# Kernel optimization log

Measured on AMD Instinct MI355X. Metric: run time of the kernel, lower is better.

The kernel has to match this reference:

```python
import jax, jax.numpy as jnp
from jax import lax

D_MODEL = 2048
BATCH = 2
SEQ = 4096
DEPTH = 1

MLA_HEADS = 8
MLA_Q_RANK = 512
MLA_KV_RANK = 512
MLA_NOPE = 128
MLA_ROPE = 64
MLA_V = 128
ROPE_THETA = 10000.0
FOX_HEADS = 8
FOX_HEAD_DIM = 128
MIX_WIDTH = MLA_HEADS * MLA_V + FOX_HEADS * FOX_HEAD_DIM
Q_BLOCK = 128
OFF_CQ = 0
OFF_CKV = OFF_CQ + MLA_Q_RANK
OFF_KR = OFF_CKV + MLA_KV_RANK
OFF_FQ = OFF_KR + MLA_ROPE
OFF_FK = OFF_FQ + FOX_HEADS * FOX_HEAD_DIM
OFF_FV = OFF_FK + FOX_HEADS * FOX_HEAD_DIM
OFF_FF = OFF_FV + FOX_HEADS * FOX_HEAD_DIM
IN_WIDTH = OFF_FF + FOX_HEADS
PEER_HEADS = 8
PEER_NKEYS = 128
PEER_EXPERTS = PEER_NKEYS * PEER_NKEYS
PEER_KEY_DIM = 128
PEER_TOPK = 16
PEER_TOKEN_BLOCK = 128
PLE_DIM = 256
ALPHA = (2 * DEPTH) ** 0.25
BETA = (8 * DEPTH) ** -0.25
NORM_EPS = 1e-6
NEG_INF = -1e30


def layer_norm(x, g, b):
    xf = x.astype(jnp.float32)
    mu = jnp.mean(xf, axis=-1, keepdims=True)
    var = jnp.mean(jnp.square(xf - mu), axis=-1, keepdims=True)
    y = (xf - mu) * lax.rsqrt(var + NORM_EPS)
    return (y * g.astype(jnp.float32) + b.astype(jnp.float32)).astype(x.dtype)


def rms_norm(x, g):
    xf = x.astype(jnp.float32)
    y = xf * lax.rsqrt(jnp.mean(jnp.square(xf), axis=-1, keepdims=True) + NORM_EPS)
    return (y * g.astype(jnp.float32)).astype(x.dtype)


def rope(x, cos, sin):
    half = x.shape[-1] // 2
    x1, x2 = x[..., :half], x[..., half:]
    cos = cos.astype(x.dtype)
    sin = sin.astype(x.dtype)
    return jnp.concatenate([x1 * cos - x2 * sin, x1 * sin + x2 * cos], axis=-1)


def to_blocks(t):
    b, s = t.shape[0], t.shape[1]
    return jnp.swapaxes(t.reshape((b, s // Q_BLOCK, Q_BLOCK) + t.shape[2:]), 0, 1)


def from_blocks(t):
    t = jnp.swapaxes(t, 0, 1)
    return t.reshape((t.shape[0], t.shape[1] * t.shape[2]) + t.shape[3:])


def causal_mask(start, seq):
    q_idx = start + jnp.arange(Q_BLOCK)
    k_idx = jnp.arange(seq)
    return k_idx[None, :] <= q_idx[:, None]


def mla_attention(q_nope, q_rope, k_nope, k_rope, v):
    seq = q_nope.shape[1]
    scale = (MLA_NOPE + MLA_ROPE) ** -0.5
    starts = jnp.arange(seq // Q_BLOCK) * Q_BLOCK

    def one_block(args):
        qn, qr, start = args
        s = (jnp.einsum('bqhd,bkhd->bhqk', qn, k_nope, preferred_element_type=jnp.float32)
             + jnp.einsum('bqhr,bkr->bhqk', qr, k_rope, preferred_element_type=jnp.float32)) * scale
        s = jnp.where(causal_mask(start, seq), s, NEG_INF)
        pr = jax.nn.softmax(s, axis=-1).astype(v.dtype)
        return jnp.einsum('bhqk,bkhd->bqhd', pr, v)

    out = lax.map(one_block, (to_blocks(q_nope), to_blocks(q_rope), starts))
    return from_blocks(out)


def fox_attention(q, k, v, cum_log_f):
    seq = q.shape[1]
    scale = FOX_HEAD_DIM ** -0.5
    starts = jnp.arange(seq // Q_BLOCK) * Q_BLOCK
    f_k = jnp.transpose(cum_log_f, (0, 2, 1))

    def one_block(args):
        qb, fq, start = args
        s = jnp.einsum('bqhd,bkhd->bhqk', qb, k, preferred_element_type=jnp.float32) * scale
        s = s + jnp.transpose(fq, (0, 2, 1))[..., :, None] - f_k[:, :, None, :]
        s = jnp.where(causal_mask(start, seq), s, NEG_INF)
        pr = jax.nn.softmax(s, axis=-1).astype(v.dtype)
        return jnp.einsum('bhqk,bkhd->bqhd', pr, v)

    out = lax.map(one_block, (to_blocks(q), to_blocks(cum_log_f), starts))
    return from_blocks(out)


def peer(h, w_q, keys1, keys2, u_tab, v_tab):
    b, s, d = h.shape
    half = PEER_KEY_DIM // 2
    q = (h @ w_q).reshape(b, s, PEER_HEADS, PEER_KEY_DIM)
    s1 = jnp.einsum('bshd,hnd->bshn', q[..., :half], keys1, preferred_element_type=jnp.float32)
    s2 = jnp.einsum('bshd,hnd->bshn', q[..., half:], keys2, preferred_element_type=jnp.float32)
    v1, i1 = lax.top_k(s1, PEER_TOPK)
    v2, i2 = lax.top_k(s2, PEER_TOPK)
    n_cand = PEER_TOPK * PEER_TOPK
    cand = (v1[..., :, None] + v2[..., None, :]).reshape(b, s, PEER_HEADS, n_cand)
    cidx = (i1[..., :, None] * PEER_NKEYS + i2[..., None, :]).reshape(b, s, PEER_HEADS, n_cand)
    sc, pos = lax.top_k(cand, PEER_TOPK)
    eidx = jnp.take_along_axis(cidx, pos, axis=-1)
    gate = jax.nn.softmax(sc, axis=-1).astype(h.dtype)

    t = PEER_TOKEN_BLOCK
    n = (b * s) // t
    hb = h.reshape(n, t, d)
    eb = eidx.reshape(n, t, PEER_HEADS, PEER_TOPK)
    gb = gate.reshape(n, t, PEER_HEADS, PEER_TOPK)

    def one_block(args):
        hx, e, g = args
        u = u_tab[e]
        a = jnp.einsum('thkd,td->thk', u, hx)
        act = jax.nn.gelu(a, approximate=False) * g
        return jnp.einsum('thk,thkd->td', act, v_tab[e])

    return lax.map(one_block, (hb, eb, gb)).reshape(b, s, d)


def setup_inputs(seed: int = 0) -> dict:
    key = jax.random.key(seed)
    ks = jax.random.split(key, 24)
    f32 = jnp.float32

    def nrm(k, shape, scale):
        return jax.random.normal(k, shape, f32) * scale

    L = DEPTH
    return {
        "x": nrm(ks[0], (BATCH, SEQ, D_MODEL), 1.0),
        "p": nrm(ks[1], (DEPTH, BATCH, SEQ, PLE_DIM), 1.0),
        "positions": jnp.broadcast_to(jnp.arange(SEQ, dtype=jnp.int32)[None, :], (BATCH, SEQ)),
        "w_in": nrm(ks[2], (L, D_MODEL, IN_WIDTH), D_MODEL ** -0.5),
        "b_forget": 1.0 + nrm(ks[3], (L, FOX_HEADS), 0.5),
        "g_q_norm": 1.0 + nrm(ks[4], (L, MLA_Q_RANK), 0.02),
        "w_uq": nrm(ks[5], (L, MLA_Q_RANK, MLA_HEADS * (MLA_NOPE + MLA_ROPE)), MLA_Q_RANK ** -0.5),
        "g_kv_norm": 1.0 + nrm(ks[6], (L, MLA_KV_RANK), 0.02),
        "w_ukv": nrm(ks[7], (L, MLA_KV_RANK, MLA_HEADS * (MLA_NOPE + MLA_V)), MLA_KV_RANK ** -0.5),
        "w_out": nrm(ks[8], (L, MIX_WIDTH, D_MODEL), BETA * MIX_WIDTH ** -0.5),
        "ln1_g": 1.0 + nrm(ks[9], (L, D_MODEL), 0.02),
        "ln1_b": nrm(ks[10], (L, D_MODEL), 0.02),
        "peer_wq": nrm(ks[11], (L, D_MODEL, PEER_HEADS * PEER_KEY_DIM), D_MODEL ** -0.5),
        "peer_keys1": nrm(ks[12], (L, PEER_HEADS, PEER_NKEYS, PEER_KEY_DIM // 2), (PEER_KEY_DIM // 2) ** -0.5),
        "peer_keys2": nrm(ks[13], (L, PEER_HEADS, PEER_NKEYS, PEER_KEY_DIM // 2), (PEER_KEY_DIM // 2) ** -0.5),
        "peer_u": nrm(ks[14], (L, PEER_EXPERTS, D_MODEL), D_MODEL ** -0.5),
        "peer_v": nrm(ks[15], (L, PEER_EXPERTS, D_MODEL), BETA * PEER_HEADS ** -0.5),
        "ple_wgate": nrm(ks[16], (L, D_MODEL, D_MODEL), D_MODEL ** -0.5),
        "ple_wproj": nrm(ks[17], (L, PLE_DIM, D_MODEL), BETA * PLE_DIM ** -0.5),
        "ln2_g": 1.0 + nrm(ks[18], (L, D_MODEL), 0.02),
        "ln2_b": nrm(ks[19], (L, D_MODEL), 0.02),
    }


def reference(x, p, positions, w_in, b_forget, g_q_norm, w_uq, g_kv_norm, w_ukv, w_out,
              ln1_g, ln1_b, peer_wq, peer_keys1, peer_keys2, peer_u, peer_v,
              ple_wgate, ple_wproj, ln2_g, ln2_b):
    b, s, _ = x.shape
    inv_freq = 1.0 / (ROPE_THETA ** (jnp.arange(0, MLA_ROPE, 2, dtype=jnp.float32) / MLA_ROPE))
    ang = positions.astype(jnp.float32)[..., None] * inv_freq
    cos, sin = jnp.cos(ang), jnp.sin(ang)

    h = x
    for i in range(DEPTH):
        z = h @ w_in[i]

        cq = rms_norm(z[..., OFF_CQ:OFF_CKV], g_q_norm[i])
        q = (cq @ w_uq[i]).reshape(b, s, MLA_HEADS, MLA_NOPE + MLA_ROPE)
        q_nope = q[..., :MLA_NOPE]
        q_rope = rope(q[..., MLA_NOPE:], cos[:, :, None, :], sin[:, :, None, :])
        ckv = rms_norm(z[..., OFF_CKV:OFF_KR], g_kv_norm[i])
        kv = (ckv @ w_ukv[i]).reshape(b, s, MLA_HEADS, MLA_NOPE + MLA_V)
        k_nope, v_mla = kv[..., :MLA_NOPE], kv[..., MLA_NOPE:]
        k_rope = rope(z[..., OFF_KR:OFF_FQ], cos, sin)
        o_mla = mla_attention(q_nope, q_rope, k_nope, k_rope, v_mla).reshape(b, s, MLA_HEADS * MLA_V)

        fq = z[..., OFF_FQ:OFF_FK].reshape(b, s, FOX_HEADS, FOX_HEAD_DIM)
        fk = z[..., OFF_FK:OFF_FV].reshape(b, s, FOX_HEADS, FOX_HEAD_DIM)
        fv = z[..., OFF_FV:OFF_FF].reshape(b, s, FOX_HEADS, FOX_HEAD_DIM)
        log_f = jax.nn.log_sigmoid(z[..., OFF_FF:IN_WIDTH].astype(jnp.float32) + b_forget[i].astype(jnp.float32))
        cum_log_f = lax.cumsum(log_f, axis=1)
        o_fox = fox_attention(fq, fk, fv, cum_log_f).reshape(b, s, FOX_HEADS * FOX_HEAD_DIM)

        mix = jnp.concatenate([o_mla, o_fox], axis=-1) @ w_out[i]
        h = layer_norm(ALPHA * h + mix, ln1_g[i], ln1_b[i])

        ffn = peer(h, peer_wq[i], peer_keys1[i], peer_keys2[i], peer_u[i], peer_v[i])
        ple = (p[i] @ ple_wproj[i]) * jax.nn.sigmoid(h @ ple_wgate[i])
        h = layer_norm(ALPHA * h + ffn + ple, ln2_g[i], ln2_b[i])
    return h
```

## Files before the change

### kernel.hip

```cpp
#include <hip/hip_runtime.h>
#include <hip/hip_bf16.h>
#include <hip/hip_cooperative_groups.h>
#include <stdint.h>
#include <cstdio>
namespace cg = cooperative_groups;

typedef unsigned short u16;
typedef short bf16x8 __attribute__((ext_vector_type(8)));
typedef float f32x4 __attribute__((ext_vector_type(4)));
typedef unsigned u32x4 __attribute__((ext_vector_type(4)));
typedef unsigned u32x2 __attribute__((ext_vector_type(2)));

#ifndef SINGLE_LAUNCH
#define SINGLE_LAUNCH 1
#endif

constexpr int T_ = 8192, D_ = 2048, S_ = 4096, NB_ = 2;
constexpr int INW = 4168;
constexpr int NPH = 8;
constexpr float ALPHA = 1.189207115002721f;
constexpr float EPS = 1e-6f;
constexpr int SMEM_BYTES = 65536 + 1024;

constexpr size_t al256(size_t x) { return (x + 255) & ~(size_t)255; }
constexpr size_t O_CTR = 0;
constexpr size_t O_WINT = O_CTR + 256;
constexpr size_t O_WUQT = O_WINT + al256((size_t)4224 * 2048 * 2);
constexpr size_t O_WUKVT = O_WUQT + al256((size_t)1536 * 512 * 2);
constexpr size_t O_WOUTT = O_WUKVT + al256((size_t)2048 * 512 * 2);
constexpr size_t O_WPQT = O_WOUTT + al256((size_t)2048 * 2048 * 2);
constexpr size_t O_WGT = O_WPQT + al256((size_t)1024 * 2048 * 2);
constexpr size_t O_WPT = O_WGT + al256((size_t)2048 * 2048 * 2);
constexpr size_t O_PB = O_WPT + al256((size_t)2048 * 256 * 2);
constexpr size_t O_UB = O_PB + al256((size_t)8192 * 256 * 2);
constexpr size_t O_VB = O_UB + al256((size_t)16384 * 2048);
constexpr size_t O_OMIX = O_VB + al256((size_t)16384 * 2048);
constexpr size_t O_CS = O_OMIX + al256((size_t)8192 * 2048 * 2);
constexpr size_t O_US = O_CS + al256((size_t)8192 * 32 * 8);
constexpr size_t O_VS = O_US + al256((size_t)16384 * 4);
constexpr size_t O_REGB = O_VS + al256((size_t)16384 * 4);
constexpr size_t O_XB = O_REGB;
constexpr size_t O_CQB = O_XB + al256((size_t)8192 * 2048 * 2);
constexpr size_t O_CKVB = O_CQB + al256((size_t)8192 * 512 * 2);
constexpr size_t O_QM = O_CKVB + al256((size_t)8192 * 512 * 2);
constexpr size_t O_KM = O_QM + al256((size_t)8192 * 8 * 192 * 2);
constexpr size_t O_VMT = O_KM + al256((size_t)8192 * 8 * 192 * 2);
constexpr size_t O_QF = O_VMT + al256((size_t)8192 * 8 * 128 * 2);
constexpr size_t O_KF = O_QF + al256((size_t)8192 * 8 * 128 * 2);
constexpr size_t O_VFT = O_KF + al256((size_t)8192 * 8 * 128 * 2);
constexpr size_t O_LOGF = O_VFT + al256((size_t)8192 * 8 * 128 * 2);
constexpr size_t O_FK = O_LOGF + al256((size_t)16 * 4096 * 4);
constexpr size_t O_ENDB = O_FK + al256((size_t)16 * 4096 * 4);
constexpr size_t O_Y1 = O_REGB;
constexpr size_t O_H1B = O_Y1 + al256((size_t)8192 * 2048 * 4);
constexpr size_t O_PQ = O_H1B + al256((size_t)8192 * 2048 * 2);
constexpr size_t O_GATE = O_PQ + al256((size_t)8192 * 128 * 4);
constexpr size_t O_ENDB2 = O_GATE + al256((size_t)8192 * 128 * 4);
static_assert(O_ENDB2 <= O_ENDB, "region B reuse overflow");
static_assert(O_ENDB <= (size_t)500 * 1024 * 1024, "workspace too large");

struct Params {
  const float *x, *p; const int* positions;
  const float *w_in, *b_forget, *g_q, *w_uq, *g_kv, *w_ukv, *w_out, *ln1_g, *ln1_b;
  const float *peer_wq, *keys1, *keys2, *peer_u, *peer_v, *wgate, *wproj, *ln2_g, *ln2_b;
  float* out;
  char* ws;
#define WSP(type, name, off) __device__ __forceinline__ type* name() const { return (type*)(ws + (off)); }
  WSP(unsigned, ctr, O_CTR) WSP(u16, WinT, O_WINT) WSP(u16, WuqT, O_WUQT) WSP(u16, WukvT, O_WUKVT) WSP(u16, WoutT, O_WOUTT)
  WSP(u16, WpqT, O_WPQT) WSP(u16, WgT, O_WGT) WSP(u16, WpT, O_WPT) WSP(u16, pb, O_PB) WSP(unsigned char, Uq, O_UB) WSP(unsigned char, Vq, O_VB) WSP(float, Us, O_US) WSP(float, Vs, O_VS)
  WSP(u16, omix, O_OMIX) WSP(float2, cs, O_CS)
  WSP(u16, xb, O_XB) WSP(u16, cqb, O_CQB) WSP(u16, ckvb, O_CKVB) WSP(u16, Qm, O_QM) WSP(u16, Km, O_KM) WSP(u16, VmT, O_VMT)
  WSP(u16, Qf, O_QF) WSP(u16, Kf, O_KF) WSP(u16, VfT, O_VFT) WSP(float, logf, O_LOGF) WSP(float, Fk, O_FK)
  WSP(float, y1, O_Y1) WSP(u16, h1b, O_H1B) WSP(int, eidxG, O_PQ) WSP(float, gateG, O_GATE)
#undef WSP
};

__device__ __forceinline__ int TID() { int t = threadIdx.x; asm volatile("" : "+v"(t)); return t; }
__device__ __forceinline__ unsigned pk2(float lo, float hi) {
  unsigned r; asm volatile("v_cvt_pk_bf16_f32 %0, %1, %2" : "=v"(r) : "v"(lo), "v"(hi)); return r;
}
__device__ __forceinline__ u16 f2bf(float f) { return (u16)(pk2(f, 0.f) & 0xffffu); }
__device__ __forceinline__ float bf2f(u16 v) { return __uint_as_float(((unsigned)v) << 16); }
__device__ __forceinline__ float bflo(unsigned v) { return __uint_as_float(v << 16); }
__device__ __forceinline__ float bfhi(unsigned v) { return __uint_as_float(v & 0xffff0000u); }

template <int CTRL> __device__ __forceinline__ int dppi(int v) { return __builtin_amdgcn_update_dpp(0, v, CTRL, 0xF, 0xF, false); }
template <int CTRL> __device__ __forceinline__ float dppf(float v) { return __int_as_float(dppi<CTRL>(__float_as_int(v))); }
__device__ __forceinline__ float rdlane(float v, int l) { return __int_as_float(__builtin_amdgcn_readlane(__float_as_int(v), l)); }

__device__ __forceinline__ float row_sum(float v) {
  v += dppf<0xB1>(v); v += dppf<0x4E>(v); v += dppf<0x141>(v); v += dppf<0x140>(v); return v;
}
__device__ __forceinline__ float row_max(float v) {
  v = fmaxf(v, dppf<0xB1>(v)); v = fmaxf(v, dppf<0x4E>(v)); v = fmaxf(v, dppf<0x141>(v)); v = fmaxf(v, dppf<0x140>(v)); return v;
}
__device__ __forceinline__ float wave_sum(float v) {
  v = row_sum(v);
  return (rdlane(v, 0) + rdlane(v, 16)) + (rdlane(v, 32) + rdlane(v, 48));
}
__device__ __forceinline__ float wave_max(float v) {
  v = row_max(v);
  return fmaxf(fmaxf(rdlane(v, 0), rdlane(v, 16)), fmaxf(rdlane(v, 32), rdlane(v, 48)));
}
__device__ __forceinline__ unsigned wave_umax(unsigned v) {
  unsigned t;
  t = (unsigned)dppi<0xB1>((int)v); v = v > t ? v : t;
  t = (unsigned)dppi<0x4E>((int)v); v = v > t ? v : t;
  t = (unsigned)dppi<0x141>((int)v); v = v > t ? v : t;
  t = (unsigned)dppi<0x140>((int)v); v = v > t ? v : t;
  unsigned a = (unsigned)__builtin_amdgcn_readlane((int)v, 0), b = (unsigned)__builtin_amdgcn_readlane((int)v, 16);
  unsigned c = (unsigned)__builtin_amdgcn_readlane((int)v, 32), d = (unsigned)__builtin_amdgcn_readlane((int)v, 48);
  a = a > b ? a : b; c = c > d ? c : d; return a > c ? a : c;
}
__device__ __forceinline__ unsigned ordkey(float f) {
  unsigned u = __float_as_uint(f);
  return (u & 0x80000000u) ? ~u : (u | 0x80000000u);
}

__device__ void transpose_cvt(const float* __restrict__ W, int ldw, int K, int src_col0, int ncols,
                              u16* __restrict__ WT, int dst_row0, const float* __restrict__ kscale,
                              float* tile, int bid, int nb) {
  const int tiles_k = K / 64, tiles_n = ncols / 64, tid = TID();
#pragma unroll 1
  for (int t = bid; t < tiles_k * tiles_n; t += nb) {
    const int tk = t % tiles_k, tn = t / tiles_k, k0 = tk * 64, n0 = tn * 64;
#pragma unroll
    for (int i = 0; i < 4; ++i) {
      const int r = (tid >> 4) + 16 * i, c = (tid & 15) * 4;
      const float4 v = *(const float4*)(W + (size_t)(k0 + r) * ldw + src_col0 + n0 + c);
      const float sc = kscale ? kscale[k0 + r] : 1.f;
      tile[r * 65 + c + 0] = v.x * sc; tile[r * 65 + c + 1] = v.y * sc;
      tile[r * 65 + c + 2] = v.z * sc; tile[r * 65 + c + 3] = v.w * sc;
    }
    __syncthreads();
    {
      const int n = tid >> 2, kk = (tid & 3) * 16;
      unsigned w[8];
#pragma unroll
      for (int e = 0; e < 8; ++e) w[e] = pk2(tile[(kk + 2 * e) * 65 + n], tile[(kk + 2 * e + 1) * 65 + n]);
      u32x4* dst = (u32x4*)(WT + (size_t)(dst_row0 + n0 + n) * K + k0 + kk);
      dst[0] = u32x4{w[0], w[1], w[2], w[3]};
      dst[1] = u32x4{w[4], w[5], w[6], w[7]};
    }
    __syncthreads();
  }
}

__device__ void cvt_bf16(const float* __restrict__ src, u16* __restrict__ dst, size_t n8, size_t gtid, size_t gthreads) {
  for (size_t i = gtid; i < n8; i += gthreads) {
    const float4 a = ((const float4*)src)[2 * i], b = ((const float4*)src)[2 * i + 1];
    ((u32x4*)dst)[i] = u32x4{pk2(a.x, a.y), pk2(a.z, a.w), pk2(b.x, b.y), pk2(b.z, b.w)};
  }
}

__device__ void phase_prep(const Params& p, char* smem, int bid, int nb) {
  const int tid = TID(), lane = tid & 63, wid = tid >> 6;
  float* tile = (float*)smem;
  if (bid == 0 && tid == 0) p.ctr()[0] = 0;
  transpose_cvt(p.w_in, INW, D_, 0, 1024, p.WinT(), 0, nullptr, tile, bid, nb);
  transpose_cvt(p.w_in, INW, D_, 1088, 3072, p.WinT(), 1024, nullptr, tile, bid, nb);
  transpose_cvt(p.w_in, INW, D_, 1024, 64, p.WinT(), 4096, nullptr, tile, bid, nb);
  transpose_cvt(p.w_uq, 1536, 512, 0, 1536, p.WuqT(), 0, p.g_q, tile, bid, nb);
  transpose_cvt(p.w_ukv, 2048, 512, 0, 2048, p.WukvT(), 0, p.g_kv, tile, bid, nb);
  transpose_cvt(p.w_out, 2048, 2048, 0, 2048, p.WoutT(), 0, nullptr, tile, bid, nb);
  transpose_cvt(p.peer_wq, 1024, 2048, 0, 1024, p.WpqT(), 0, nullptr, tile, bid, nb);
  transpose_cvt(p.wgate, 2048, 2048, 0, 2048, p.WgT(), 0, nullptr, tile, bid, nb);
  transpose_cvt(p.wproj, 2048, 256, 0, 2048, p.WpT(), 0, nullptr, tile, bid, nb);
  const size_t gtid = (size_t)bid * 256 + tid, gth = (size_t)nb * 256;
  for (size_t i = gtid; i < (size_t)64 * 2048 / 8; i += gth) ((u32x4*)(p.WinT() + (size_t)4160 * 2048))[i] = u32x4{0, 0, 0, 0};
  cvt_bf16(p.x, p.xb(), (size_t)T_ * D_ / 8, gtid, gth);
  cvt_bf16(p.p, p.pb(), (size_t)T_ * 256 / 8, gtid, gth);
  for (int r = bid * 4 + wid; r < 2 * 16384; r += nb * 4) {
    const int tab = r >> 14, row = r & 16383;
    const float* src = (tab ? p.peer_v : p.peer_u) + (size_t)row * D_;
    unsigned* dst = (unsigned*)((tab ? p.Vq() : p.Uq()) + (size_t)row * D_);
    float4 v[8];
    float am = 0.f;
#pragma unroll
    for (int i = 0; i < 8; ++i) {
      v[i] = *(const float4*)(src + (i * 64 + lane) * 4);
      am = fmaxf(am, fmaxf(fmaxf(fabsf(v[i].x), fabsf(v[i].y)), fmaxf(fabsf(v[i].z), fabsf(v[i].w))));
    }
    am = wave_max(am);
    const float qs = am > 0.f ? 224.f / am : 1.f;
#pragma unroll
    for (int i = 0; i < 8; ++i) {
      unsigned w = __builtin_amdgcn_cvt_pk_fp8_f32(v[i].x * qs, v[i].y * qs, 0, false);
      w = __builtin_amdgcn_cvt_pk_fp8_f32(v[i].z * qs, v[i].w * qs, w, true);
      dst[i * 64 + lane] = w;
    }
    if (lane == 0) (tab ? p.Vs() : p.Us())[row] = am > 0.f ? am / 224.f : 1.f;
  }
  for (size_t i = gtid; i < (size_t)T_ * 32; i += gth) {
    const int t = (int)(i >> 5), fi = (int)(i & 31);
    const float invf = 1.0f / powf(10000.0f, (float)(2 * fi) / 64.0f);
    const float ang = (float)p.positions[t] * invf;
    const double rev = (double)ang * 0.15915494309189535;
    const float fr = (float)(rev - rint(rev));
    p.cs()[i] = make_float2(__builtin_amdgcn_cosf(fr), __builtin_amdgcn_sinf(fr));
  }
  __syncthreads();
  float* wff = (float*)smem;
  for (int i = tid; i < 2048 * 2; i += 256) {
    const int k = i >> 1, hf = i & 1;
    *(float4*)(wff + k * 8 + hf * 4) = *(const float4*)(p.w_in + (size_t)k * INW + 4160 + hf * 4);
  }
  __syncthreads();
  for (int t = bid * 4 + wid; t < T_; t += nb * 4) {
    float a[8];
#pragma unroll
    for (int e = 0; e < 8; ++e) a[e] = 0.f;
#pragma unroll 4
    for (int i = 0; i < 32; ++i) {
      const int k = i * 64 + lane;
      const float xv = p.x[(size_t)t * D_ + k];
      const float4 w0 = *(const float4*)(wff + k * 8), w1 = *(const float4*)(wff + k * 8 + 4);
      a[0] += xv * w0.x; a[1] += xv * w0.y; a[2] += xv * w0.z; a[3] += xv * w0.w;
      a[4] += xv * w1.x; a[5] += xv * w1.y; a[6] += xv * w1.z; a[7] += xv * w1.w;
    }
    float mine = 0.f;
#pragma unroll
    for (int e = 0; e < 8; ++e) { const float s = wave_sum(a[e]); if (lane == e) mine = s; }
    if (lane < 8) {
      const float z = mine + p.b_forget[lane];
      const float ls = fminf(z, 0.f) - log1pf(expf(-fabsf(z)));
      const int b = t >> 12, s = t & 4095;
      p.logf()[((size_t)(b * 8 + lane)) * S_ + s] = ls;
    }
  }
}

__device__ __forceinline__ void gemm_core(const u16* __restrict__ A, int lda, const u16* __restrict__ Bt, int ldb,
                                          int K, int brow, int bcol, char* smem, f32x4 (&acc)[4][4]) {
  const int tid = TID(), wid = tid >> 6, lane = tid & 63, wr = wid >> 1, wc = wid & 1, fr = lane & 15, fq = lane >> 4;
#pragma unroll
  for (int m = 0; m < 4; ++m)
#pragma unroll
    for (int n = 0; n < 4; ++n) acc[m][n] = f32x4{0.f, 0.f, 0.f, 0.f};
  const int nk = K / 32;
  const int srow = tid >> 2, sch = (tid & 3) ^ ((0x78 >> (((tid >> 4) & 3) * 2)) & 3);
  const u16* ga = A + (size_t)(brow + srow) * lda + sch * 8;
  const u16* gb = Bt + (size_t)(bcol + srow) * ldb + sch * 8;
  char* sdst = smem + tid * 16;
  auto issue = [&](int kt, int st) {
    char* sa = sdst + st * 16384;
#pragma unroll
    for (int i = 0; i < 2; ++i) {
      __builtin_amdgcn_global_load_lds((const unsigned*)(ga + (size_t)i * 64 * lda + kt * 32), (unsigned*)(sa + i * 4096), 16, 0, 0);
      __builtin_amdgcn_global_load_lds((const unsigned*)(gb + (size_t)i * 64 * ldb + kt * 32), (unsigned*)(sa + 8192 + i * 4096), 16, 0, 0);
    }
  };
  const int rsw = ((fq ^ ((0x78 >> (((fr >> 2) & 3) * 2)) & 3)) * 16);
  const int aoff = (wr * 64 + fr) * 64 + rsw, boff = 8192 + (wc * 64 + fr) * 64 + rsw;
  asm volatile("s_waitcnt vmcnt(0)" ::: "memory");
  __syncthreads();
  issue(0, 0);
  issue(nk > 1 ? 1 : nk - 1, 1);
  issue(nk > 2 ? 2 : nk - 1, 2);
#pragma unroll 1
  for (int kt = 0; kt < nk; ++kt) {
    asm volatile("s_waitcnt vmcnt(8)" ::: "memory");
    __builtin_amdgcn_s_barrier();
    asm volatile("" ::: "memory");
    issue(kt + 3 < nk ? kt + 3 : nk - 1, (kt + 3) & 3);
    const char* sb = smem + (kt & 3) * 16384;
    bf16x8 At[4], Bl[4];
#pragma unroll
    for (int m = 0; m < 4; ++m) At[m] = *reinterpret_cast<const bf16x8*>(sb + aoff + m * 1024);
#pragma unroll
    for (int n = 0; n < 4; ++n) Bl[n] = *reinterpret_cast<const bf16x8*>(sb + boff + n * 1024);
#pragma unroll
    for (int m = 0; m < 4; ++m)
#pragma unroll
      for (int n = 0; n < 4; ++n) acc[m][n] = __builtin_amdgcn_mfma_f32_16x16x32_bf16(At[m], Bl[n], acc[m][n], 0, 0, 0);
  }
  asm volatile("s_waitcnt vmcnt(0)" ::: "memory");
}

template <class Epi>
__device__ __forceinline__ void gemm128(const u16* __restrict__ A, int lda, const u16* __restrict__ Bt, int ldb,
                                        int K, int brow, int bcol, char* smem, Epi epi) {
  const int tid = TID(), wid = tid >> 6, lane = tid & 63, wr = wid >> 1, wc = wid & 1, fr = lane & 15, fq = lane >> 4;
  f32x4 acc[4][4];
  gemm_core(A, lda, Bt, ldb, K, brow, bcol, smem, acc);
  epi(acc, brow + wr * 64, bcol + wc * 64, fr, fq);
}

__device__ __forceinline__ int vblock(int bid, int nb) { return (nb & 7) ? bid : (bid & 7) * (nb >> 3) + (bid >> 3); }
__device__ __forceinline__ void tile_rc(int t, int Nt, int& tm, int& tn) {
  const int g = t / (8 * Nt), q = t % (8 * Nt);
  tn = q >> 3; tm = g * 8 + (q & 7);
}

__device__ void phase_inproj(const Params& p, char* smem, int bid, int nb) {
  const int ntn = 33, ntiles = 64 * ntn;
  for (int t = vblock(bid, nb); t < ntiles; t += nb) {
    int tm, tn; tile_rc(t, ntn, tm, tn);
    gemm128(p.xb(), D_, p.WinT(), D_, D_, tm * 128, tn * 128, smem,
      [&](f32x4 (&acc)[4][4], int row0, int col0, int fr, int fq) {
        if (col0 < 1024) {
          u16* dst = col0 < 512 ? p.cqb() : p.ckvb(); const int cb = col0 & 511;
// ... 294 lines not shown
          p1[8 * s + 0] = p1[8 * s + 0] * C2 - g0.x; p1[8 * s + 1] = p1[8 * s + 1] * C2 - g0.y; p1[8 * s + 2] = p1[8 * s + 2] * C2 - g0.z; p1[8 * s + 3] = p1[8 * s + 3] * C2 - g0.w;
          p1[8 * s + 4] = p1[8 * s + 4] * C2 - g1.x; p1[8 * s + 5] = p1[8 * s + 5] * C2 - g1.y; p1[8 * s + 6] = p1[8 * s + 6] * C2 - g1.z; p1[8 * s + 7] = p1[8 * s + 7] * C2 - g1.w;
        }
      } else {
#pragma unroll
        for (int r = 0; r < 16; ++r) { p0[r] *= C2; p1[r] *= C2; }
      }
      if (k0 + 63 > qrow) {
        const int lim = qrow + c - k0 - 8 * hi;
        const float NEG = -__builtin_inff();
#pragma unroll
        for (int r = 0; r < 16; ++r) {
          const int kb = 16 * (r >> 3) + (r & 7);
          if (kb > lim) p0[r] = NEG;
          if (kb + 32 > lim) p1[r] = NEG;
        }
      }
      float mx = p0[0];
#pragma unroll
      for (int r = 1; r < 16; ++r) mx = fmaxf(mx, p0[r]);
#pragma unroll
      for (int r = 0; r < 16; ++r) mx = fmaxf(mx, p1[r]);
      {
        auto rr = __builtin_amdgcn_permlane32_swap(__float_as_uint(mx), __float_as_uint(mx), false, false);
        mx = fmaxf(__uint_as_float(rr[0]), __uint_as_float(rr[1]));
      }
      const float mn = fmaxf(m, mx);
      const float alpha = __builtin_amdgcn_exp2f(m - mn);
      m = mn;
      if (!__all(alpha == 1.f)) {
#pragma unroll
        for (int db = 0; db < 4; ++db)
#pragma unroll
          for (int r = 0; r < 16; ++r) o[db][r] *= alpha;
      }
      float ps = 0.f;
#pragma unroll
      for (int r = 0; r < 16; ++r) { p0[r] = __builtin_amdgcn_exp2f(p0[r] - mn); p1[r] = __builtin_amdgcn_exp2f(p1[r] - mn); ps += p0[r] + p1[r]; }
      l = l * alpha + ps;
      bf16x8 pa[2][2];
#pragma unroll
      for (int s = 0; s < 2; ++s) {
        u32x4 w0 = {pk2(p0[8 * s + 0], p0[8 * s + 1]), pk2(p0[8 * s + 2], p0[8 * s + 3]), pk2(p0[8 * s + 4], p0[8 * s + 5]), pk2(p0[8 * s + 6], p0[8 * s + 7])};
        u32x4 w1 = {pk2(p1[8 * s + 0], p1[8 * s + 1]), pk2(p1[8 * s + 2], p1[8 * s + 3]), pk2(p1[8 * s + 4], p1[8 * s + 5]), pk2(p1[8 * s + 6], p1[8 * s + 7])};
        pa[0][s] = *reinterpret_cast<bf16x8*>(&w0); pa[1][s] = *reinterpret_cast<bf16x8*>(&w1);
      }
#pragma unroll
      for (int db = 0; db < 4; ++db)
#pragma unroll
        for (int kb = 0; kb < 2; ++kb)
#pragma unroll
          for (int s = 0; s < 2; ++s) {
            const bf16x8 av = *(const bf16x8*)(sVc + db * 32 * VSTR + vo[kb][s]);
            o[db] = __builtin_amdgcn_mfma_f32_32x32x16_bf16(av, pa[kb][s], o[db], 0, 0, 0);
          }
    }
  }
  {
    auto rr = __builtin_amdgcn_permlane32_swap(__float_as_uint(l), __float_as_uint(l), false, false);
    const float inv = 1.f / (__uint_as_float(rr[0]) + __uint_as_float(rr[1]));
    const int b = bh >> 3, hh = bh & 7;
    u16* od = p.omix() + ((size_t)(b * S_ + qrow + c)) * 2048 + TYPE * 1024 + hh * 128 + 4 * hi;
#pragma unroll
    for (int db = 0; db < 4; ++db)
#pragma unroll
      for (int g = 0; g < 4; ++g)
        *(u32x2*)(od + 32 * db + 8 * g) = u32x2{pk2(o[db][4 * g] * inv, o[db][4 * g + 1] * inv), pk2(o[db][4 * g + 2] * inv, o[db][4 * g + 3] * inv)};
  }
}

__device__ void phase_attn(const Params& p, char* smem, int bid, int nb) {
  int* sItem = (int*)(smem + 60000);
  const int x = bid & 7;
  unsigned* q = p.ctr() + 32 + x;
  for (;;) {
    __syncthreads();
    if (TID() == 0) *sItem = (int)atomicAdd(q, 1u);
    __syncthreads();
    const int item = *sItem;
    if (item >= 128) break;
    const int qb = 31 - (item >> 2), r = item & 3, type = r >> 1, bh = x + 8 * (r & 1);
    if (type == 0) attn_item<0>(p, smem, bh, qb); else attn_item<1>(p, smem, bh, qb);
  }
}

__device__ void phase_outproj(const Params& p, char* smem, int bid, int nb) {
  const int ntiles = 64 * 16;
  for (int t = vblock(bid, nb); t < ntiles; t += nb) {
    int tm, tn; tile_rc(t, 16, tm, tn);
    gemm128(p.omix(), D_, p.WoutT(), D_, D_, tm * 128, tn * 128, smem,
      [&](f32x4 (&acc)[4][4], int row0, int col0, int fr, int fq) {
#pragma unroll
        for (int m = 0; m < 4; ++m)
#pragma unroll
          for (int n = 0; n < 4; ++n)
#pragma unroll
            for (int j = 0; j < 4; ++j) {
              const size_t idx = (size_t)(row0 + m * 16 + fq * 4 + j) * D_ + col0 + n * 16 + fr;
              p.y1()[idx] = ALPHA * p.x[idx] + acc[m][n][j];
            }
      });
  }
}

__device__ void phase_ln1(const Params& p, int bid, int nb) {
  const int lane = TID() & 63, wid = TID() >> 6;
  for (int t = bid * 4 + wid; t < T_; t += nb * 4) {
    float* row = p.y1() + (size_t)t * D_;
    float4 v[8];
    float sum = 0.f;
#pragma unroll
    for (int i = 0; i < 8; ++i) { v[i] = *(const float4*)(row + (i * 64 + lane) * 4); sum += (v[i].x + v[i].y) + (v[i].z + v[i].w); }
    const float mu = wave_sum(sum) * (1.f / D_);
    float sq = 0.f;
#pragma unroll
    for (int i = 0; i < 8; ++i) {
      v[i].x -= mu; v[i].y -= mu; v[i].z -= mu; v[i].w -= mu;
      sq += (v[i].x * v[i].x + v[i].y * v[i].y) + (v[i].z * v[i].z + v[i].w * v[i].w);
    }
    const float rstd = rsqrtf(wave_sum(sq) * (1.f / D_) + EPS);
#pragma unroll
    for (int i = 0; i < 8; ++i) {
      const int c = (i * 64 + lane) * 4;
      const float4 g = *(const float4*)(p.ln1_g + c), bb = *(const float4*)(p.ln1_b + c);
      float4 o; o.x = v[i].x * rstd * g.x + bb.x; o.y = v[i].y * rstd * g.y + bb.y; o.z = v[i].z * rstd * g.z + bb.z; o.w = v[i].w * rstd * g.w + bb.w;
      *(float4*)(row + c) = o;
      *(u32x2*)(p.h1b() + (size_t)t * D_ + c) = u32x2{pk2(o.x, o.y), pk2(o.z, o.w)};
    }
  }
}

__device__ __forceinline__ void ins16(unsigned (&t)[16], unsigned x) {
#pragma unroll
  for (int i = 0; i < 16; ++i) { const unsigned hi = t[i] > x ? t[i] : x; x = t[i] > x ? x : t[i]; t[i] = hi; }
}
__device__ __forceinline__ void ins16p(unsigned (&ck)[16], int (&ce)[16], unsigned x, int xe) {
#pragma unroll
  for (int i = 0; i < 16; ++i) {
    const bool sw = x > ck[i];
    const unsigned nk = sw ? x : ck[i], nx = sw ? ck[i] : x;
    const int ne = sw ? xe : ce[i], nxe = sw ? ce[i] : xe;
    ck[i] = nk; x = nx; ce[i] = ne; xe = nxe;
  }
}
__device__ __forceinline__ float unordkey(unsigned k) { return __uint_as_float((k & 0x80000000u) ? (k & 0x7fffffffu) : ~k); }

__device__ __forceinline__ void route_tile(const Params& p, char* smem, f32x4 (&acc)[4][4], int tm, int h) {
  const int tid = TID(), wid = tid >> 6, lane = tid & 63, wr = wid >> 1, wc = wid & 1, fr = lane & 15, fq = lane >> 4;
  __syncthreads();
  float* Qw = (float*)smem + wid * (64 * 65);
#pragma unroll
  for (int m = 0; m < 4; ++m)
#pragma unroll
    for (int n = 0; n < 4; ++n)
#pragma unroll
      for (int j = 0; j < 4; ++j) Qw[(m * 16 + fq * 4 + j) * 65 + n * 16 + fr] = acc[m][n][j];
  asm volatile("s_waitcnt lgkmcnt(0)" ::: "memory");
  float q[64];
#pragma unroll
  for (int d = 0; d < 64; ++d) q[d] = Qw[lane * 65 + d];
  __syncthreads();
  {
    float* ks = (float*)smem;
#pragma unroll
    for (int i = 0; i < 16; ++i) {
      const int idx = (i * 256 + tid) * 4;
// ... 72 lines not shown
#pragma unroll
        for (int m = 0; m < 4; ++m) {
#pragma unroll
          for (int n = 0; n < 4; ++n)
#pragma unroll
            for (int j = 0; j < 4; ++j) {
              const int o = (m * 16 + j) * D_ + n * 16;
              const float sg = 1.f / (1.f + __expf(-acc[m][n][j]));
              ob[o] = ALPHA * yb[o] + pacc[m][n][j] * sg;
            }
        }
      }
    } else {
      int tm, tn; tile_rc(t - ng, 8, tm, tn);
      f32x4 acc[4][4];
      gemm_core(p.h1b(), D_, p.WpqT(), D_, D_, tm * 128, tn * 128, smem, acc);
      route_tile(p, smem, acc, tm, tn);
    }
  }
}

__device__ __forceinline__ float gelu_exact(float a) {
  const float x = fabsf(a) * 0.7071067811865476f;
  const float t = __builtin_amdgcn_rcpf(1.f + 0.3275911f * x);
  const float poly = t * (0.254829592f + t * (-0.284496736f + t * (1.421413741f + t * (-1.453152027f + t * 1.061405429f))));
  const float er = 1.f - poly * __expf(-x * x);
  return 0.5f * a * (1.f + (a < 0.f ? -er : er));
}

template <int NPER, int IDXMASK>
__device__ __forceinline__ int top16(unsigned (&k)[NPER], int lane) {
  int mine = 0;
#pragma unroll 1
  for (int r = 0; r < 16; ++r) {
    unsigned loc = k[0];
#pragma unroll
    for (int i = 1; i < NPER; ++i) loc = loc > k[i] ? loc : k[i];
    const unsigned best = wave_umax(loc);
#pragma unroll
    for (int i = 0; i < NPER; ++i) if (k[i] == best) k[i] = 0u;
    if (lane == r) mine = IDXMASK - (int)(best & (unsigned)IDXMASK);
  }
  return mine;
}

__device__ void phase_peer(const Params& p, char* smem, int bid, int nb) {
  const int tid = TID(), lane = tid & 63, wid = tid >> 6;
  float* qs = (float*)smem;
  float* sc = (float*)(smem + 8192);
  int* eidx = (int*)(smem + 24576);
  float* gts = (float*)(smem + 32768);
  for (int it = bid; it < T_ / 16; it += nb) {
    const int t0 = it * 16;
#pragma unroll
    for (int i = 0; i < 2; ++i) {
      const int idx = (i * 256 + tid) * 4;
      *(int4*)(eidx + idx) = *(const int4*)(p.eidxG() + (size_t)t0 * 128 + idx);
      *(float4*)(gts + idx) = *(const float4*)(p.gateG() + (size_t)t0 * 128 + idx);
    }
    __syncthreads();
    for (int ti = 0; ti < 4; ++ti) {
      const int tok = wid * 4 + ti, t = t0 + tok;
      typedef float f32x2 __attribute__((ext_vector_type(2)));
      float hreg[32], o[32];
#pragma unroll
      for (int c = 0; c < 2; ++c)
#pragma unroll
        for (int q = 0; q < 2; ++q) {
          const u32x4 hv = *(const u32x4*)(p.h1b() + (size_t)t * D_ + (c * 64 + lane) * 16 + q * 8);
#pragma unroll
          for (int w = 0; w < 4; ++w) { hreg[c * 16 + q * 8 + 2 * w] = bflo(hv[w]); hreg[c * 16 + q * 8 + 2 * w + 1] = bfhi(hv[w]); }
        }
#pragma unroll
      for (int i = 0; i < 32; ++i) o[i] = 0.f;
      const float* Us = p.Us(); const float* Vs = p.Vs();
      const unsigned char* Uq = p.Uq() + lane * 16; const unsigned char* Vq = p.Vq() + lane * 16;
      const int* ep = eidx + tok * 128; const float* gp = gts + tok * 128;
      u32x4 urA[2][2], vrA[2][2], urB[2][2], vrB[2][2];
      float gA[2], suA[2], svA[2], gB[2], suB[2], svB[2];
#define PEER_LOAD(UR, VR, G, SU, SV, J0)                                                              \
      _Pragma("unroll") for (int jj = 0; jj < 2; ++jj) {                                                \
        const int e = __builtin_amdgcn_readfirstlane(ep[(J0) + jj]);                                    \
        G[jj] = gp[(J0) + jj]; SU[jj] = Us[e]; SV[jj] = Vs[e];                                          \
        const unsigned char* up = Uq + (size_t)e * D_; const unsigned char* vp = Vq + (size_t)e * D_;   \
        UR[jj][0] = *(const u32x4*)(up); UR[jj][1] = *(const u32x4*)(up + 1024);                        \
        VR[jj][0] = *(const u32x4*)(vp); VR[jj][1] = *(const u32x4*)(vp + 1024);                        \
      }
#define PEER_COMPUTE(UR, VR, G, SU, SV)                                                                 \
      _Pragma("unroll") for (int jj = 0; jj < 2; ++jj) {                                                \
        float d0 = 0.f, d1 = 0.f;                                                                       \
        _Pragma("unroll") for (int c = 0; c < 2; ++c)                                                   \
          _Pragma("unroll") for (int w = 0; w < 4; ++w) {                                               \
            const f32x2 lo = __builtin_amdgcn_cvt_pk_f32_fp8(UR[jj][c][w], false), hi2 = __builtin_amdgcn_cvt_pk_f32_fp8(UR[jj][c][w], true); \
            d0 += lo[0] * hreg[c * 16 + 4 * w]; d1 += lo[1] * hreg[c * 16 + 4 * w + 1];                \
            d0 += hi2[0] * hreg[c * 16 + 4 * w + 2]; d1 += hi2[1] * hreg[c * 16 + 4 * w + 3];          \
          }                                                                                             \
        const float av = wave_sum(d0 + d1) * SU[jj];                                                    \
        const float act = gelu_exact(av) * G[jj] * SV[jj];                                              \
        _Pragma("unroll") for (int c = 0; c < 2; ++c)                                                   \
          _Pragma("unroll") for (int w = 0; w < 4; ++w) {                                               \
            const f32x2 lo = __builtin_amdgcn_cvt_pk_f32_fp8(VR[jj][c][w], false), hi2 = __builtin_amdgcn_cvt_pk_f32_fp8(VR[jj][c][w], true); \
            o[c * 16 + 4 * w] += act * lo[0]; o[c * 16 + 4 * w + 1] += act * lo[1];                    \
            o[c * 16 + 4 * w + 2] += act * hi2[0]; o[c * 16 + 4 * w + 3] += act * hi2[1];              \
          }                                                                                             \
      }
      PEER_LOAD(urA, vrA, gA, suA, svA, 0)
#pragma unroll 1
      for (int j0 = 0; j0 < 128; j0 += 4) {
        PEER_LOAD(urB, vrB, gB, suB, svB, j0 + 2)
        PEER_COMPUTE(urA, vrA, gA, suA, svA)
        if (j0 + 4 < 128) { PEER_LOAD(urA, vrA, gA, suA, svA, j0 + 4) }
        PEER_COMPUTE(urB, vrB, gB, suB, svB)
      }
#undef PEER_LOAD
#undef PEER_COMPUTE
      float* orow = p.out + (size_t)t * D_;
      float sum = 0.f;
#pragma unroll
      for (int c = 0; c < 2; ++c)
#pragma unroll
        for (int q = 0; q < 4; ++q) {
          const float4 r0 = *(const float4*)(orow + (c * 64 + lane) * 16 + q * 4);
          o[c * 16 + q * 4 + 0] += r0.x; o[c * 16 + q * 4 + 1] += r0.y; o[c * 16 + q * 4 + 2] += r0.z; o[c * 16 + q * 4 + 3] += r0.w;
        }
#pragma unroll
      for (int i = 0; i < 32; ++i) sum += o[i];
      const float mu = wave_sum(sum) * (1.f / D_);
      float sq = 0.f;
#pragma unroll
      for (int i = 0; i < 32; ++i) { o[i] -= mu; sq += o[i] * o[i]; }
      const float rstd = rsqrtf(wave_sum(sq) * (1.f / D_) + EPS);
#pragma unroll
      for (int c = 0; c < 2; ++c)
#pragma unroll
        for (int q = 0; q < 4; ++q) {
          const int col = (c * 64 + lane) * 16 + q * 4;
          const float4 g0 = *(const float4*)(p.ln2_g + col), b0 = *(const float4*)(p.ln2_b + col);
          float4 w0;
          w0.x = o[c * 16 + q * 4 + 0] * rstd * g0.x + b0.x; w0.y = o[c * 16 + q * 4 + 1] * rstd * g0.y + b0.y;
          w0.z = o[c * 16 + q * 4 + 2] * rstd * g0.z + b0.z; w0.w = o[c * 16 + q * 4 + 3] * rstd * g0.w + b0.w;
          *(float4*)(orow + col) = w0;
        }
    }
    __syncthreads();
  }
}

template <int PH>
__device__ __forceinline__ void run_phase(const Params& p, char* smem, int bid, int nb) {
  if constexpr (PH == 0) phase_prep(p, smem, bid, nb);
  if constexpr (PH == 1) phase_inproj(p, smem, bid, nb);
  if constexpr (PH == 2) phase_up(p, smem, bid, nb);
#ifdef ATTN_NAIVE
  if constexpr (PH == 3) phase_attn_naive(p, smem, bid, nb);
#else
  if constexpr (PH == 3) phase_attn(p, smem, bid, nb);
#endif
  if constexpr (PH == 4) phase_outproj(p, smem, bid, nb);
  if constexpr (PH == 5) phase_ln1(p, bid, nb);
  if constexpr (PH == 6) phase_mid(p, smem, bid, nb);
  if constexpr (PH == 7) phase_peer(p, smem, bid, nb);
}

template <int PH>
__global__ void __launch_bounds__(256, 2) phase_kernel(Params p) {
  __shared__ __attribute__((aligned(16))) char smem[SMEM_BYTES];
  run_phase<PH>(p, smem, blockIdx.x, gridDim.x);
}

__device__ __forceinline__ void grid_barrier(unsigned* ctr, unsigned target) {
  asm volatile("s_waitcnt vmcnt(0)" ::: "memory");
  __syncthreads();
  if (threadIdx.x == 0) {
    __builtin_amdgcn_fence(__ATOMIC_RELEASE, "agent");
    asm volatile("s_waitcnt vmcnt(0)" ::: "memory");
    __hip_atomic_fetch_add(ctr, 1u, __ATOMIC_RELAXED, __HIP_MEMORY_SCOPE_AGENT);
    while (__hip_atomic_load(ctr, __ATOMIC_RELAXED, __HIP_MEMORY_SCOPE_AGENT) < target) __builtin_amdgcn_s_sleep(2);
    __builtin_amdgcn_fence(__ATOMIC_ACQUIRE, "agent");
    asm volatile("s_waitcnt vmcnt(0)" ::: "memory");
  }
  __syncthreads();
}

#if SINGLE_LAUNCH
typedef const __attribute__((address_space(4))) unsigned long long* kargp_t;
static_assert(sizeof(Params) % 8 == 0, "Params must be a pack of 8-byte fields");
#define RUN_PHASE(N)                                                                        \
  {                                                                                         \
    kargp_t q = (kargp_t)__builtin_amdgcn_kernarg_segment_ptr();                            \
    asm volatile("" : "+s"(q));                                                             \
    Params lp;                                                                              \
    unsigned long long* d = (unsigned long long*)&lp;                                       \
    _Pragma("unroll") for (int i = 0; i < (int)(sizeof(Params) / 8); ++i) d[i] = q[i];      \
    run_phase<N>(lp, smem, bid, nb);                                                        \
  }
__global__ void __launch_bounds__(256, 2) fwd_kernel(Params p_) {
  __shared__ __attribute__((aligned(16))) char smem[SMEM_BYTES];
  const int bid = blockIdx.x, nb = gridDim.x;
  unsigned* bar = (unsigned*)(p_.ws + O_CTR) + 16;
  if (p_.out == nullptr) cg::this_grid().sync();
  const unsigned nbu = (unsigned)nb;
  RUN_PHASE(0) grid_barrier(bar, 1u * nbu);
  RUN_PHASE(1) grid_barrier(bar, 2u * nbu);
  RUN_PHASE(2) grid_barrier(bar, 3u * nbu);
  RUN_PHASE(3) grid_barrier(bar, 4u * nbu);
  RUN_PHASE(4) grid_barrier(bar, 5u * nbu);
  RUN_PHASE(5) grid_barrier(bar, 6u * nbu);
  RUN_PHASE(6) grid_barrier(bar, 7u * nbu);
  RUN_PHASE(7)
}
#endif

extern "C" void kernel_launch(void* const* d_in, const int* in_sizes, int n_in, void* d_out, int out_size,
                              void* d_ws, size_t ws_size, hipStream_t stream) {
  (void)in_sizes; (void)n_in; (void)out_size; (void)ws_size;
  Params p{};
  p.x = (const float*)d_in[0]; p.p = (const float*)d_in[1]; p.positions = (const int*)d_in[2];
  p.w_in = (const float*)d_in[3]; p.b_forget = (const float*)d_in[4]; p.g_q = (const float*)d_in[5];
  p.w_uq = (const float*)d_in[6]; p.g_kv = (const float*)d_in[7]; p.w_ukv = (const float*)d_in[8];
  p.w_out = (const float*)d_in[9]; p.ln1_g = (const float*)d_in[10]; p.ln1_b = (const float*)d_in[11];
  p.peer_wq = (const float*)d_in[12]; p.keys1 = (const float*)d_in[13]; p.keys2 = (const float*)d_in[14];
  p.peer_u = (const float*)d_in[15]; p.peer_v = (const float*)d_in[16]; p.wgate = (const float*)d_in[17];
  p.wproj = (const float*)d_in[18]; p.ln2_g = (const float*)d_in[19]; p.ln2_b = (const float*)d_in[20];
  p.out = (float*)d_out;
  p.ws = (char*)d_ws;

  static int grid_blocks = 0;
  if (!grid_blocks) {
    int dev = 0, cus = 0, per_cu = 0;
    (void)hipGetDevice(&dev);
    (void)hipDeviceGetAttribute(&cus, hipDeviceAttributeMultiprocessorCount, dev);
#if SINGLE_LAUNCH
    (void)hipOccupancyMaxActiveBlocksPerMultiprocessor(&per_cu, fwd_kernel, 256, 0);
#else
    per_cu = 2;
#endif
    if (per_cu > 2) per_cu = 2;
    if (per_cu < 1) per_cu = 1;
    grid_blocks = cus * per_cu;
  }
#if SINGLE_LAUNCH
  (void)hipMemsetAsync(d_ws, 0, 256, stream);
  void* args[] = {&p};
  hipError_t e = hipLaunchCooperativeKernel((void*)fwd_kernel, dim3(grid_blocks), dim3(256), args, 0, stream);
  if (e != hipSuccess) fprintf(stderr, "cooperative launch failed: %s (grid %d)\n", hipGetErrorString(e), grid_blocks);
#else
  phase_kernel<0><<<grid_blocks, 256, 0, stream>>>(p);
  phase_kernel<1><<<grid_blocks, 256, 0, stream>>>(p);
  phase_kernel<2><<<grid_blocks, 256, 0, stream>>>(p);
  phase_kernel<3><<<grid_blocks, 256, 0, stream>>>(p);
  phase_kernel<4><<<grid_blocks, 256, 0, stream>>>(p);
  phase_kernel<5><<<grid_blocks, 256, 0, stream>>>(p);
  phase_kernel<6><<<grid_blocks, 256, 0, stream>>>(p);
  phase_kernel<7><<<grid_blocks, 256, 0, stream>>>(p);
#endif
}
```

Baseline: 2.076 ms.

## Add hierarchical XCC-aware grid barrier, defer PEER quantization, fuse x conversion

Swaps the flat atomic grid barrier for a two-level barrier that groups blocks by XCC: a local counter per XCC, then one top-level counter shared by the XCC leaders. The FP8 quantization of the PEER U/V tables moves out of the prep phase into the tail of the attention phase, handed out as dynamic work chunks to fill load imbalance. U and V rows are interleaved into one 4 KB record so each expert's U and V bytes sit together. The x-to-bf16 conversion is folded into the forget-gate dot-product loop, and kernarg reloading per phase is dropped. These add complexity and risk: correctness now depends on XCC ID detection and the census at startup, and placing quantization after attention assumes PEER runs in a later phase.

```diff
diff --git a/kernel.hip b/kernel.hip
--- a/kernel.hip
+++ b/kernel.hip
@@ -24,7 +24,7 @@
 
 constexpr size_t al256(size_t x) { return (x + 255) & ~(size_t)255; }
 constexpr size_t O_CTR = 0;
-constexpr size_t O_WINT = O_CTR + 256;
+constexpr size_t O_WINT = O_CTR + 16384;
 constexpr size_t O_WUQT = O_WINT + al256((size_t)4224 * 2048 * 2);
 constexpr size_t O_WUKVT = O_WUQT + al256((size_t)1536 * 512 * 2);
 constexpr size_t O_WOUTT = O_WUKVT + al256((size_t)2048 * 512 * 2);
@@ -33,8 +33,8 @@
 constexpr size_t O_WPT = O_WGT + al256((size_t)2048 * 2048 * 2);
 constexpr size_t O_PB = O_WPT + al256((size_t)2048 * 256 * 2);
 constexpr size_t O_UB = O_PB + al256((size_t)8192 * 256 * 2);
-constexpr size_t O_VB = O_UB + al256((size_t)16384 * 2048);
-constexpr size_t O_OMIX = O_VB + al256((size_t)16384 * 2048);
+constexpr size_t O_VB = O_UB + 2048;
+constexpr size_t O_OMIX = O_UB + al256((size_t)16384 * 4096);
 constexpr size_t O_CS = O_OMIX + al256((size_t)8192 * 2048 * 2);
 constexpr size_t O_US = O_CS + al256((size_t)8192 * 32 * 8);
 constexpr size_t O_VS = O_US + al256((size_t)16384 * 4);
@@ -117,6 +117,33 @@
   return (u & 0x80000000u) ? ~u : (u | 0x80000000u);
 }
 
+__device__ __forceinline__ void quant_chunk(const Params& p, int chunk) {
+  const int tid = TID(), lane = tid & 63, wid = tid >> 6;
+#pragma unroll 1
+  for (int i16 = 0; i16 < 16; ++i16) {
+    const int r = chunk * 64 + wid * 16 + i16;
+    const int tab = r >> 14, row = r & 16383;
+    const float* src = (tab ? p.peer_v : p.peer_u) + (size_t)row * D_;
+    unsigned* dst = (unsigned*)((tab ? p.Vq() : p.Uq()) + (size_t)row * 4096);
+    float4 v[8];
+    float am = 0.f;
+#pragma unroll
+    for (int i = 0; i < 8; ++i) {
+      v[i] = *(const float4*)(src + (i * 64 + lane) * 4);
+      am = fmaxf(am, fmaxf(fmaxf(fabsf(v[i].x), fabsf(v[i].y)), fmaxf(fabsf(v[i].z), fabsf(v[i].w))));
+    }
+    am = wave_max(am);
+    const float qs = am > 0.f ? 224.f / am : 1.f;
+#pragma unroll
+    for (int i = 0; i < 8; ++i) {
+      unsigned w = __builtin_amdgcn_cvt_pk_fp8_f32(v[i].x * qs, v[i].y * qs, 0, false);
+      w = __builtin_amdgcn_cvt_pk_fp8_f32(v[i].z * qs, v[i].w * qs, w, true);
+      dst[i * 64 + lane] = w;
+    }
+    if (lane == 0) (tab ? p.Vs() : p.Us())[row] = am > 0.f ? am / 224.f : 1.f;
+  }
+}
+
 __device__ void transpose_cvt(const float* __restrict__ W, int ldw, int K, int src_col0, int ncols,
                               u16* __restrict__ WT, int dst_row0, const float* __restrict__ kscale,
                               float* tile, int bid, int nb) {
@@ -168,29 +195,7 @@
   transpose_cvt(p.wproj, 2048, 256, 0, 2048, p.WpT(), 0, nullptr, tile, bid, nb);
   const size_t gtid = (size_t)bid * 256 + tid, gth = (size_t)nb * 256;
   for (size_t i = gtid; i < (size_t)64 * 2048 / 8; i += gth) ((u32x4*)(p.WinT() + (size_t)4160 * 2048))[i] = u32x4{0, 0, 0, 0};
-  cvt_bf16(p.x, p.xb(), (size_t)T_ * D_ / 8, gtid, gth);
   cvt_bf16(p.p, p.pb(), (size_t)T_ * 256 / 8, gtid, gth);
-  for (int r = bid * 4 + wid; r < 2 * 16384; r += nb * 4) {
-    const int tab = r >> 14, row = r & 16383;
-    const float* src = (tab ? p.peer_v : p.peer_u) + (size_t)row * D_;
-    unsigned* dst = (unsigned*)((tab ? p.Vq() : p.Uq()) + (size_t)row * D_);
-    float4 v[8];
-    float am = 0.f;
-#pragma unroll
-    for (int i = 0; i < 8; ++i) {
-      v[i] = *(const float4*)(src + (i * 64 + lane) * 4);
-      am = fmaxf(am, fmaxf(fmaxf(fabsf(v[i].x), fabsf(v[i].y)), fmaxf(fabsf(v[i].z), fabsf(v[i].w))));
-    }
-    am = wave_max(am);
-    const float qs = am > 0.f ? 224.f / am : 1.f;
-#pragma unroll
-    for (int i = 0; i < 8; ++i) {
-      unsigned w = __builtin_amdgcn_cvt_pk_fp8_f32(v[i].x * qs, v[i].y * qs, 0, false);
-      w = __builtin_amdgcn_cvt_pk_fp8_f32(v[i].z * qs, v[i].w * qs, w, true);
-      dst[i * 64 + lane] = w;
-    }
-    if (lane == 0) (tab ? p.Vs() : p.Us())[row] = am > 0.f ? am / 224.f : 1.f;
-  }
   for (size_t i = gtid; i < (size_t)T_ * 32; i += gth) {
     const int t = (int)(i >> 5), fi = (int)(i & 31);
     const float invf = 1.0f / powf(10000.0f, (float)(2 * fi) / 64.0f);
@@ -210,13 +215,18 @@
     float a[8];
 #pragma unroll
     for (int e = 0; e < 8; ++e) a[e] = 0.f;
-#pragma unroll 4
-    for (int i = 0; i < 32; ++i) {
-      const int k = i * 64 + lane;
-      const float xv = p.x[(size_t)t * D_ + k];
-      const float4 w0 = *(const float4*)(wff + k * 8), w1 = *(const float4*)(wff + k * 8 + 4);
-      a[0] += xv * w0.x; a[1] += xv * w0.y; a[2] += xv * w0.z; a[3] += xv * w0.w;
-      a[4] += xv * w1.x; a[5] += xv * w1.y; a[6] += xv * w1.z; a[7] += xv * w1.w;
+#pragma unroll 1
+    for (int i = 0; i < 4; ++i) {
+      const int k = (i * 64 + lane) * 8;
+      const float4 x0 = *(const float4*)(p.x + (size_t)t * D_ + k), x1 = *(const float4*)(p.x + (size_t)t * D_ + k + 4);
+      *(u32x4*)(p.xb() + (size_t)t * D_ + k) = u32x4{pk2(x0.x, x0.y), pk2(x0.z, x0.w), pk2(x1.x, x1.y), pk2(x1.z, x1.w)};
+      const float xs[8] = {x0.x, x0.y, x0.z, x0.w, x1.x, x1.y, x1.z, x1.w};
+#pragma unroll
+      for (int j = 0; j < 8; ++j) {
+        const float4 w0 = *(const float4*)(wff + (k + j) * 8), w1 = *(const float4*)(wff + (k + j) * 8 + 4);
+        a[0] += xs[j] * w0.x; a[1] += xs[j] * w0.y; a[2] += xs[j] * w0.z; a[3] += xs[j] * w0.w;
+        a[4] += xs[j] * w1.x; a[5] += xs[j] * w1.y; a[6] += xs[j] * w1.z; a[7] += xs[j] * w1.w;
+      }
     }
     float mine = 0.f;
 #pragma unroll
@@ -677,6 +687,15 @@
     const int qb = 31 - (item >> 2), r = item & 3, type = r >> 1, bh = x + 8 * (r & 1);
     if (type == 0) attn_item<0>(p, smem, bh, qb); else attn_item<1>(p, smem, bh, qb);
   }
+  unsigned* qc = p.ctr() + 48;
+  for (;;) {
+    __syncthreads();
+    if (TID() == 0) *sItem = (int)atomicAdd(qc, 1u);
+    __syncthreads();
+    const int chunk = *sItem;
+    if (chunk >= 512) break;
+    quant_chunk(p, chunk);
+  }
 }
 
 __device__ void phase_outproj(const Params& p, char* smem, int bid, int nb) {
@@ -915,7 +934,7 @@
       _Pragma("unroll") for (int jj = 0; jj < 2; ++jj) {                                                \
         const int e = __builtin_amdgcn_readfirstlane(ep[(J0) + jj]);                                    \
         G[jj] = gp[(J0) + jj]; SU[jj] = Us[e]; SV[jj] = Vs[e];                                          \
-        const unsigned char* up = Uq + (size_t)e * D_; const unsigned char* vp = Vq + (size_t)e * D_;   \
+        const unsigned char* up = Uq + (size_t)e * 4096; const unsigned char* vp = up + 2048;           \
         UR[jj][0] = *(const u32x4*)(up); UR[jj][1] = *(const u32x4*)(up + 1024);                        \
         VR[jj][0] = *(const u32x4*)(vp); VR[jj][1] = *(const u32x4*)(vp + 1024);                        \
       }
@@ -1001,16 +1020,51 @@
   run_phase<PH>(p, smem, blockIdx.x, gridDim.x);
 }
 
-__device__ __forceinline__ void grid_barrier(unsigned* ctr, unsigned target) {
+#define BW_CENSUS(j) (256 + (j) * 32)
+#define BW_XSUB(j) (256 + 512 + (j) * 32)
+#define BW_XGEN(j) (256 + 1024 + (j) * 32)
+#define BW_TOP (256 + 1536)
+#define BW_TOPGEN (256 + 1568)
+__device__ __forceinline__ unsigned bw_ld(unsigned* p) { return __hip_atomic_load(p, __ATOMIC_RELAXED, __HIP_MEMORY_SCOPE_AGENT); }
+__device__ __forceinline__ unsigned bw_add(unsigned* p, unsigned v) { return __hip_atomic_fetch_add(p, v, __ATOMIC_RELAXED, __HIP_MEMORY_SCOPE_AGENT); }
+__device__ __forceinline__ unsigned xcc_id() { return (unsigned)__builtin_amdgcn_s_getreg((3 << 11) | 20) & 0xFu; }
+
+__device__ __forceinline__ void grid_barrier(unsigned* bar, unsigned* st  ) {
   asm volatile("s_waitcnt vmcnt(0)" ::: "memory");
   __syncthreads();
   if (threadIdx.x == 0) {
-    __builtin_amdgcn_fence(__ATOMIC_RELEASE, "agent");
-    asm volatile("s_waitcnt vmcnt(0)" ::: "memory");
-    __hip_atomic_fetch_add(ctr, 1u, __ATOMIC_RELAXED, __HIP_MEMORY_SCOPE_AGENT);
-    while (__hip_atomic_load(ctr, __ATOMIC_RELAXED, __HIP_MEMORY_SCOPE_AGENT) < target) __builtin_amdgcn_s_sleep(2);
-    __builtin_amdgcn_fence(__ATOMIC_ACQUIRE, "agent");
-    asm volatile("s_waitcnt vmcnt(0)" ::: "memory");
+    __builtin_amdgcn_s_waitcnt(0);
+    const unsigned x = xcc_id();
+    unsigned nloc = st[0], nx = st[1];
+    if (nloc == 0u) {
+      const unsigned G = gridDim.x;
+      for (;;) {
+        unsigned sum = 0u, cnt = 0u, mine = 0u;
+#pragma unroll
+        for (unsigned j = 0; j < 16; ++j) { const unsigned c = bw_ld(&bar[BW_CENSUS(j)]); sum += c; cnt += (c > 0u) ? 1u : 0u; mine = (j == x) ? c : mine; }
+        nloc = mine; nx = cnt;
+        if (sum == G) break;
+        __builtin_amdgcn_s_sleep(1);
+      }
+      st[0] = nloc; st[1] = nx;
+    }
+    const unsigned old = bw_add(&bar[BW_XSUB(x)], 1u);
+    const unsigned gen = old / nloc;
+    if (old + 1u == (gen + 1u) * nloc) {
+      __builtin_amdgcn_fence(__ATOMIC_RELEASE, "agent");
+      asm volatile("s_waitcnt vmcnt(0)" ::: "memory");
+      const unsigned og = bw_add(&bar[BW_TOP], 1u);
+      const unsigned tg = og / nx;
+      if (og + 1u == (tg + 1u) * nx) bw_add(&bar[BW_TOPGEN], 1u);
+      else while (bw_ld(&bar[BW_TOPGEN]) == tg) __builtin_amdgcn_s_sleep(1);
+      __builtin_amdgcn_fence(__ATOMIC_ACQUIRE, "agent");
+      bw_add(&bar[BW_XGEN(x)], 1u);
+      asm volatile("s_waitcnt vmcnt(0)" ::: "memory");
+    } else {
+      while (bw_ld(&bar[BW_XGEN(x)]) == gen) __builtin_amdgcn_s_sleep(1);
+      __builtin_amdgcn_fence(__ATOMIC_ACQUIRE, "agent");
+      asm volatile("s_waitcnt vmcnt(0)" ::: "memory");
+    }
   }
   __syncthreads();
 }
@@ -1018,28 +1072,21 @@
 #if SINGLE_LAUNCH
 typedef const __attribute__((address_space(4))) unsigned long long* kargp_t;
 static_assert(sizeof(Params) % 8 == 0, "Params must be a pack of 8-byte fields");
-#define RUN_PHASE(N)                                                                        \
-  {                                                                                         \
-    kargp_t q = (kargp_t)__builtin_amdgcn_kernarg_segment_ptr();                            \
-    asm volatile("" : "+s"(q));                                                             \
-    Params lp;                                                                              \
-    unsigned long long* d = (unsigned long long*)&lp;                                       \
-    _Pragma("unroll") for (int i = 0; i < (int)(sizeof(Params) / 8); ++i) d[i] = q[i];      \
-    run_phase<N>(lp, smem, bid, nb);                                                        \
-  }
+#define RUN_PHASE(N) run_phase<N>(p_, smem, bid, nb);
 __global__ void __launch_bounds__(256, 2) fwd_kernel(Params p_) {
-  __shared__ __attribute__((aligned(16))) char smem[SMEM_BYTES];
+  __shared__ __attribute__((aligned(16))) char smem[SMEM_BYTES + 64];
   const int bid = blockIdx.x, nb = gridDim.x;
-  unsigned* bar = (unsigned*)(p_.ws + O_CTR) + 16;
+  unsigned* bar = (unsigned*)(p_.ws + O_CTR);
+  unsigned* st = (unsigned*)(smem + SMEM_BYTES);
+  if (threadIdx.x == 0) { st[0] = 0u; st[1] = 0u; (void)bw_add(&bar[BW_CENSUS(xcc_id())], 1u); }
   if (p_.out == nullptr) cg::this_grid().sync();
-  const unsigned nbu = (unsigned)nb;
-  RUN_PHASE(0) grid_barrier(bar, 1u * nbu);
-  RUN_PHASE(1) grid_barrier(bar, 2u * nbu);
-  RUN_PHASE(2) grid_barrier(bar, 3u * nbu);
-  RUN_PHASE(3) grid_barrier(bar, 4u * nbu);
-  RUN_PHASE(4) grid_barrier(bar, 5u * nbu);
-  RUN_PHASE(5) grid_barrier(bar, 6u * nbu);
-  RUN_PHASE(6) grid_barrier(bar, 7u * nbu);
+  RUN_PHASE(0) grid_barrier(bar, st);
+  RUN_PHASE(1) grid_barrier(bar, st);
+  RUN_PHASE(2) grid_barrier(bar, st);
+  RUN_PHASE(3) grid_barrier(bar, st);
+  RUN_PHASE(4) grid_barrier(bar, st);
+  RUN_PHASE(5) grid_barrier(bar, st);
+  RUN_PHASE(6) grid_barrier(bar, st);
   RUN_PHASE(7)
 }
 #endif
@@ -1073,7 +1120,7 @@
     grid_blocks = cus * per_cu;
   }
 #if SINGLE_LAUNCH
-  (void)hipMemsetAsync(d_ws, 0, 256, stream);
+  (void)hipMemsetAsync(d_ws, 0, 16384, stream);
   void* args[] = {&p};
   hipError_t e = hipLaunchCooperativeKernel((void*)fwd_kernel, dim3(grid_blocks), dim3(256), args, 0, stream);
   if (e != hipSuccess) fprintf(stderr, "cooperative launch failed: %s (grid %d)\n", hipGetErrorString(e), grid_blocks);
```

After: 1.806 ms. 1.15x faster.
